# Optimization experiments

Hardware: AMD Instinct MI355X
Metric: run time of the kernel (lower is better)

Reference implementation:

```python
import math
import jax, jax.numpy as jnp
from jax import lax
import numpy as np

D_MODEL = 2048
BATCH = 1
SEQ = 8192
DEPTH = 4

BRANCH_WIDTH = 1024
N_BRANCH = 3
DIL_PAIRS = ((128, 1), (512, 4), (2048, 16))
N_DIL_GROUPS = 3
A_HEADS = 8
A_HEAD_DIM = 128
HY_BANDS = 16
HY_EMB_DIM = 1 + 2 * HY_BANDS
HY_FFN = 64
HY_ORDER = 2
HY_SHORT = 3
HY_TARGET = 1e-2
HY_FAST_PCT = 0.3
HY_SLOW_PCT = 1.5
C_HEADS = 8
C_QK_DIM = 64
C_V_DIM = 128
Q_BLOCK = 128
N_BUCKETS = 32
REL_MAX_DIST = 1024
N_BIAS_HEADS = N_DIL_GROUPS * A_HEADS + C_HEADS
NORM_EPS = 1e-6
NEG = -1e30

A_QKV_COLS = N_DIL_GROUPS * 3 * A_HEADS * A_HEAD_DIM
B_IN_COLS = (HY_ORDER + 1) * BRANCH_WIDTH
C_QKV_COLS = 2 * 2 * C_HEADS * C_QK_DIM + C_HEADS * C_V_DIM
MERGE_COLS = N_BRANCH * D_MODEL
COL_SIZES = (A_QKV_COLS, BRANCH_WIDTH, B_IN_COLS, BRANCH_WIDTH, C_QKV_COLS, BRANCH_WIDTH, MERGE_COLS)
IN_COLS = int(sum(COL_SIZES))
SPLITS = [int(s) for s in np.cumsum(COL_SIZES)[:-1]]


def rms_norm(x, g):
    xf = x.astype(jnp.float32)
    y = xf * lax.rsqrt(jnp.mean(xf * xf, axis=-1, keepdims=True) + NORM_EPS)
    return (y * g.astype(jnp.float32)).astype(x.dtype)


def t5_bucket(rel):
    nb = N_BUCKETS // 2
    max_exact = nb // 2
    ret = (rel > 0).astype(jnp.int32) * nb
    n = jnp.abs(rel)
    nf = jnp.maximum(n, 1).astype(jnp.float32)
    large = max_exact + (jnp.log(nf / max_exact) / math.log(REL_MAX_DIST / max_exact) * (nb - max_exact)).astype(jnp.int32)
    large = jnp.minimum(large, nb - 1)
    return ret + jnp.where(n < max_exact, n, large)


def dilated_group(q, k, v, bias_tab, dil, reach):
    B, S, H, hd = q.shape
    n = S // dil
    blk = reach
    nb = -(-n // blk)
    n_pad = nb * blk

    def split_res(t):
        return t.reshape(B, n, dil, H, hd).transpose(0, 2, 3, 1, 4)

    qs, ks, vs = split_res(q), split_res(k), split_res(v)
    qb = jnp.pad(qs, ((0, 0), (0, 0), (0, 0), (0, n_pad - n), (0, 0))).reshape(B, dil, H, nb, blk, hd)

    def band(t):
        tp = jnp.pad(t, ((0, 0), (0, 0), (0, 0), (blk, n_pad - n + blk), (0, 0)))
        tb = tp.reshape(B, dil, H, nb + 2, blk, hd)
        return jnp.concatenate([tb[:, :, :, :-2], tb[:, :, :, 1:-1], tb[:, :, :, 2:]], axis=4)

    kb, vb = band(ks), band(vs)
    t_idx = jnp.arange(blk)[:, None]
    u_idx = jnp.arange(3 * blk)[None, :]
    rel = u_idx - blk - t_idx
    m_k = jnp.arange(nb)[:, None, None] * blk - blk + u_idx
    valid = (jnp.abs(rel) <= reach)[None] & (m_k >= 0) & (m_k < n)
    bias = bias_tab[t5_bucket(rel * dil)].astype(jnp.float32).transpose(2, 0, 1)
    scale = 1.0 / math.sqrt(hd)
    logits = jnp.einsum('bdhnqc,bdhnkc->bdhnqk', qb, kb, preferred_element_type=jnp.float32) * scale
    logits = jnp.where(valid[None, None, None], logits + bias[None, None, :, None], NEG)
    lse = jax.nn.logsumexp(logits, axis=-1)
    p = jnp.exp(logits - lse[..., None])
    o = jnp.einsum('bdhnqk,bdhnkc->bdhnqc', p.astype(v.dtype), vb)
    o = o.reshape(B, dil, H, n_pad, hd)[:, :, :, :n].transpose(0, 3, 1, 2, 4).reshape(B, S, H, hd)
    lse = lse.reshape(B, dil, H, n_pad)[..., :n].transpose(0, 3, 1, 2).reshape(B, S, H)
    return o, lse


def diff_attention(q, k, v, lam, bias_tab):
    B, S, H, _, dq = q.shape
    nqb = S // Q_BLOCK
    qb = q.reshape(B, nqb, Q_BLOCK, H, 2, dq).transpose(1, 0, 2, 3, 4, 5)
    kpos = jnp.arange(S)
    scale = 1.0 / math.sqrt(dq)

    def one_block(args):
        qblk, bi = args
        qpos = bi * Q_BLOCK + jnp.arange(Q_BLOCK)
        bias = bias_tab[t5_bucket(kpos[None, :] - qpos[:, None])].astype(jnp.float32).transpose(2, 0, 1)
        logits = jnp.einsum('bqhcd,bkhcd->bhcqk', qblk, k, preferred_element_type=jnp.float32) * scale
        p = jax.nn.softmax(logits + bias[None, :, None], axis=-1)
        a = p[:, :, 0] - lam * p[:, :, 1]
        return jnp.einsum('bhqk,bkhd->bqhd', a.astype(v.dtype), v)

    o = lax.map(one_block, (qb, jnp.arange(nqb)))
    return o.transpose(1, 0, 2, 3, 4).reshape(B, S, H, v.shape[-1])


def short_conv(u, w):
    C = u.shape[-1]
    pad = HY_SHORT // 2
    return lax.conv_general_dilated(u, w[:, None, :].astype(u.dtype), window_strides=(1,), padding=((pad, pad),),
                                    dimension_numbers=('NWC', 'WIO', 'NWC'), feature_group_count=C)


def hyena_filters(L, w1, b1, freq, w2, b2, w3):
    f32 = jnp.float32
    t = jnp.linspace(0.0, 1.0, L, dtype=f32)[:, None]
    w = 2.0 * math.pi * jnp.arange(L, dtype=f32)[:, None] / L
    fb = jnp.linspace(1e-4, HY_BANDS - 1, HY_BANDS, dtype=f32)[None]
    z = jnp.concatenate([t, jnp.cos(fb * w), -jnp.sin(fb * w)], axis=-1)
    freq = freq.astype(f32)
    hid = jnp.sin(freq[0] * (z @ w1.astype(f32) + b1.astype(f32)))
    hid = jnp.sin(freq[1] * (hid @ w2.astype(f32) + b2.astype(f32)))
    h = (hid @ w3.astype(f32)).reshape(L, HY_ORDER, 2, BRANCH_WIDTH)
    max_decay = math.log(HY_TARGET) / HY_FAST_PCT
    min_decay = math.log(HY_TARGET) / HY_SLOW_PCT
    deltas = jnp.linspace(min_decay, max_decay, BRANCH_WIDTH, dtype=f32)
    decay = jnp.exp(-t * jnp.abs(deltas)[None])
    return h * decay[:, None, None, :]


def fft_conv(z, h):
    L = z.shape[1]
    n = 2 * L
    Z = jnp.fft.rfft(z, n=n, axis=1)
    Hf = jnp.fft.rfft(h, n=n, axis=0)
    return jnp.fft.irfft(Z * Hf[None], n=n, axis=1)[:, :L]


def bidir_long_conv(z, h_fwd, h_bwd, skip):
    zf = z.astype(jnp.float32)
    y = fft_conv(zf, h_fwd) + jnp.flip(fft_conv(jnp.flip(zf, 1), h_bwd), 1) + skip.astype(jnp.float32) * zf
    return y.astype(z.dtype)


def setup_inputs(seed: int = 0) -> dict:
    key = jax.random.key(seed)
    ks = jax.random.split(key, 20)
    f32 = jnp.float32
    nrm = lambda k, shape, s: jax.random.normal(k, shape, f32) * s
    return {
        "x": nrm(ks[0], (BATCH, SEQ, D_MODEL), 1.0),
        "norm_g": 1.0 + nrm(ks[1], (DEPTH, D_MODEL), 0.02),
        "final_g": 1.0 + nrm(ks[2], (D_MODEL,), 0.02),
        "w_in": nrm(ks[3], (DEPTH, D_MODEL, IN_COLS), D_MODEL ** -0.5),
        "merge_b": nrm(ks[4], (DEPTH, N_BRANCH, D_MODEL), 0.02),
        "rel_bias": nrm(ks[5], (N_BUCKETS, N_BIAS_HEADS), 0.2),
        "hy_conv": nrm(ks[6], (DEPTH, HY_SHORT, B_IN_COLS), HY_SHORT ** -0.5),
        "hy_w1": nrm(ks[7], (DEPTH, HY_EMB_DIM, HY_FFN), HY_EMB_DIM ** -0.5),
        "hy_b1": nrm(ks[8], (DEPTH, HY_FFN), 0.1),
        "hy_freq": 1.0 + nrm(ks[9], (DEPTH, 2, HY_FFN), 0.05),
        "hy_w2": nrm(ks[10], (DEPTH, HY_FFN, HY_FFN), HY_FFN ** -0.5),
        "hy_b2": nrm(ks[11], (DEPTH, HY_FFN), 0.1),
        "hy_w3": nrm(ks[12], (DEPTH, HY_FFN, HY_ORDER * 2 * BRANCH_WIDTH), 0.05 * HY_FFN ** -0.5),
        "hy_skip": nrm(ks[13], (DEPTH, HY_ORDER, BRANCH_WIDTH), 0.5),
        "diff_lam": nrm(ks[14], (DEPTH, 4, C_QK_DIM), 0.1),
        "diff_g": 1.0 + nrm(ks[15], (DEPTH, C_V_DIM), 0.02),
        "w_proj": nrm(ks[16], (DEPTH, N_BRANCH, BRANCH_WIDTH, D_MODEL), BRANCH_WIDTH ** -0.5),
        "w_out": nrm(ks[17], (DEPTH, D_MODEL, D_MODEL), D_MODEL ** -0.5),
    }


def reference(x, norm_g, final_g, w_in, merge_b, rel_bias, hy_conv, hy_w1, hy_b1, hy_freq, hy_w2, hy_b2, hy_w3,
              hy_skip, diff_lam, diff_g, w_proj, w_out):
    B, S, _ = x.shape
    W = BRANCH_WIDTH
    for l in range(DEPTH):
        h = rms_norm(x, norm_g[l])
        proj = h @ w_in[l]
        a_qkv, a_gate, b_in, b_gate, c_qkv, c_gate, merge = jnp.split(proj, SPLITS, axis=-1)

        a_qkv = a_qkv.reshape(B, S, N_DIL_GROUPS, 3, A_HEADS, A_HEAD_DIM)
        outs, lses = [], []
        for g, (win, dil) in enumerate(DIL_PAIRS):
            o_g, lse_g = dilated_group(a_qkv[:, :, g, 0], a_qkv[:, :, g, 1], a_qkv[:, :, g, 2],
                                       rel_bias[:, g * A_HEADS:(g + 1) * A_HEADS], dil, win // (2 * dil))
            outs.append(o_g)
            lses.append(lse_g)
        wts = jax.nn.softmax(jnp.stack(lses), axis=0)
        a_out = jnp.einsum('gbsh,gbshd->bshd', wts, jnp.stack(outs).astype(jnp.float32)).astype(x.dtype)
        a_out = a_out.reshape(B, S, W) * jax.nn.silu(a_gate)

        u = short_conv(b_in, hy_conv[l])
        v, x1, x2 = jnp.split(u, 3, axis=-1)
        filt = hyena_filters(S, hy_w1[l], hy_b1[l], hy_freq[l], hy_w2[l], hy_b2[l], hy_w3[l])
        z = v
        for o, gate in enumerate((x1, x2)):
            z = gate * bidir_long_conv(z, filt[:, o, 0], filt[:, o, 1], hy_skip[l, o])
        b_out = z * jax.nn.silu(b_gate)

        qk_w = 2 * C_HEADS * C_QK_DIM
        cq = c_qkv[..., :qk_w].reshape(B, S, C_HEADS, 2, C_QK_DIM)
        ck = c_qkv[..., qk_w:2 * qk_w].reshape(B, S, C_HEADS, 2, C_QK_DIM)
        cv = c_qkv[..., 2 * qk_w:].reshape(B, S, C_HEADS, C_V_DIM)
        lam_init = 0.8 - 0.6 * math.exp(-0.3 * l)
        dl = diff_lam[l].astype(jnp.float32)
        lam = jnp.exp(jnp.sum(dl[0] * dl[1])) - jnp.exp(jnp.sum(dl[2] * dl[3])) + lam_init
        c_o = diff_attention(cq, ck, cv, lam, rel_bias[:, N_DIL_GROUPS * A_HEADS:])
        c_o = rms_norm(c_o, diff_g[l]) * (1.0 - lam_init)
        c_out = c_o.reshape(B, S, W) * jax.nn.silu(c_gate)

        branches = jnp.stack([a_out, b_out, c_out], axis=2)
        proj_b = jnp.einsum('bsnw,nwd->bsnd', branches, w_proj[l])
        gates = jax.nn.sigmoid(merge.reshape(B, S, N_BRANCH, D_MODEL) + merge_b[l])
        y = jnp.sum(gates * proj_b, axis=2)
        x = x + y @ w_out[l]
    return rms_norm(x, final_g)
```

## Files before the change

### kernel.hip

```cpp
#include <hip/hip_runtime.h>
#include <hip/hip_cooperative_groups.h>
#include <cstdio>
namespace cg = cooperative_groups;
#define DI __device__ __forceinline__
#define LAS __attribute__((address_space(3)))
typedef unsigned short bf16_t;
typedef short bf16x8 __attribute__((ext_vector_type(8)));
typedef short s16x4 __attribute__((ext_vector_type(4)));
typedef float f32x4 __attribute__((ext_vector_type(4)));
typedef float f32x16 __attribute__((ext_vector_type(16)));
typedef float f32x2 __attribute__((ext_vector_type(2)));
typedef float cf __attribute__((ext_vector_type(2)));
typedef __bf16 bf16x2n __attribute__((ext_vector_type(2)));
typedef unsigned u32x2 __attribute__((ext_vector_type(2)));
typedef unsigned u32x4 __attribute__((ext_vector_type(4)));

DI unsigned pk2(float lo, float hi) { f32x2 v = {lo, hi}; return __builtin_bit_cast(unsigned, __builtin_convertvector(v, bf16x2n)); }
DI float bflo(unsigned u) { return __uint_as_float(u << 16); }
DI float bfhi(unsigned u) { return __uint_as_float(u & 0xffff0000u); }
DI float silu_f(float x) { return x * __builtin_amdgcn_rcpf(1.0f + __expf(-x)); }
DI float sigm_f(float x) { return __builtin_amdgcn_rcpf(1.0f + __expf(-x)); }

DI int tidx() { int t = threadIdx.x; asm volatile("" : "+v"(t)); return t; }

// ... 589 lines not shown
    constexpr int M = 1 << LOGM, q = M >> 2;
#pragma unroll 8
    for (int t = tid; t < 4096; t += NTHR) {
        const int j = t & (q - 1), base = (t >> (LOGM - 2)) * M + j;
        const hc w1 = htwidc((float)j * (1.0f / M)), w2 = hcmul(w1, w1), w3 = hcmul(w2, w1);
        constexpr int QP = (q >= 256) ? (q + (q >> 4) + (q >> 8)) : ((q == 16) ? 17 : 1);
        LAS hc* xp = X + XI(base);
        hc b0 = xp[0], b1 = hcmul(xp[QP], w1), b2 = hcmul(xp[2 * QP], w2), b3 = hcmul(xp[3 * QP], w3);
        hinv4(b0, b1, b2, b3);
        xp[0] = b0; xp[QP] = b1; xp[2 * QP] = b2; xp[3 * QP] = b3;
    }
}
template <int LOGM> DI void hfwd16(hc (&v)[16], int j) {
    constexpr int M = 1 << LOGM, q = M >> 4;
#pragma unroll
    for (int n = 0; n < 4; ++n) {
        hfwd4(v[n], v[n + 4], v[n + 8], v[n + 12]);
        const hc w1 = htwid((float)(j + n * q) * (1.0f / M)), w2 = hcmul(w1, w1), w3 = hcmul(w2, w1);
        v[n + 4] = hcmul(v[n + 4], w1); v[n + 8] = hcmul(v[n + 8], w2); v[n + 12] = hcmul(v[n + 12], w3);
    }
    const hc u1 = htwid((float)j * (4.0f / M)), u2 = hcmul(u1, u1), u3 = hcmul(u2, u1);
#pragma unroll
    for (int m = 0; m < 4; ++m) {
        hfwd4(v[4 * m], v[4 * m + 1], v[4 * m + 2], v[4 * m + 3]);
        v[4 * m + 1] = hcmul(v[4 * m + 1], u1); v[4 * m + 2] = hcmul(v[4 * m + 2], u2); v[4 * m + 3] = hcmul(v[4 * m + 3], u3);
    }
}
template <int LOGM> DI void hinv16(hc (&v)[16], int j) {
    constexpr int M = 1 << LOGM, q = M >> 4;
    const hc u1 = htwidc((float)j * (4.0f / M)), u2 = hcmul(u1, u1), u3 = hcmul(u2, u1);
#pragma unroll
    for (int m = 0; m < 4; ++m) {
        v[4 * m + 1] = hcmul(v[4 * m + 1], u1); v[4 * m + 2] = hcmul(v[4 * m + 2], u2); v[4 * m + 3] = hcmul(v[4 * m + 3], u3);
        hinv4(v[4 * m], v[4 * m + 1], v[4 * m + 2], v[4 * m + 3]);
    }
#pragma unroll
    for (int n = 0; n < 4; ++n) {
        const hc w1 = htwidc((float)(j + n * q) * (1.0f / M)), w2 = hcmul(w1, w1), w3 = hcmul(w2, w1);
        v[n + 4] = hcmul(v[n + 4], w1); v[n + 8] = hcmul(v[n + 8], w2); v[n + 12] = hcmul(v[n + 12], w3);
        hinv4(v[n], v[n + 4], v[n + 8], v[n + 12]);
    }
}
template <int LOGM, bool FWD> DI void h_r16_pass(LAS hc* X, int tid) {
    asm volatile("" : "+v"(tid));
    constexpr int M = 1 << LOGM, q = M >> 4;
#pragma unroll
    for (int t = tid; t < 1024; t += NTHR) {
        const int j = t & (q - 1), base = (t >> (LOGM - 4)) * M + j;
        constexpr int QP = (q >= 256) ? (q + (q >> 4) + (q >> 8)) : ((q == 16) ? 17 : 1);
        LAS hc* xp = X + XI(base);
        hc v[16];
#pragma unroll
        for (int n = 0; n < 16; ++n) v[n] = xp[n * QP];
        if (FWD) hfwd16<LOGM>(v, j); else hinv16<LOGM>(v, j);
#pragma unroll
        for (int n = 0; n < 16; ++n) xp[n * QP] = v[n];
    }
}
DI void fft_conv_h(LAS hc* X, const f32x4* spec, int tid) {
    hfwd_r4_pass<14>(X, tid); __syncthreads();
    h_r16_pass<12, true>(X, tid); __syncthreads();
    h_r16_pass<8, true>(X, tid); __syncthreads();
    h_r16_pass<4, true>(X, tid); __syncthreads();
#pragma unroll 8
    for (int r = 0; r < 16; ++r) {
        const int k = tid + NTHR * r; const int pp = rev4(k);
        const f32x4 sp = spec[k]; const cf P = (cf){sp[0], sp[1]} * 256.0f, Mq = (cf){sp[2], sp[3]} * 256.0f;
        const hc zh = X[XI(pp)]; const cf z = (cf){(float)zh.x, (float)zh.y};
        if (k == 0) { const cf y = cmul(z, P) + cmul((cf){z.x, -z.y}, Mq); X[XI(pp)] = (hc){(_Float16)y.x, (_Float16)y.y}; }
        else { const int pm = rev4(16384 - k); const hc zmh = X[XI(pm)]; const cf zm = (cf){(float)zmh.x, (float)zmh.y};
            const cf y = cmul(z, P) + cmul((cf){zm.x, -zm.y}, Mq);
            const cf t = cmul((cf){zm.x, -zm.y}, P) + cmul(z, Mq);
            X[XI(pp)] = (hc){(_Float16)y.x, (_Float16)y.y}; X[XI(pm)] = (hc){(_Float16)t.x, (_Float16)(-t.y)}; }
    }
    if (tid == 0) { const int pp = rev4(8192); const f32x4 sp = spec[8192]; const hc zh = X[XI(pp)]; const cf z = (cf){(float)zh.x, (float)zh.y};
        const cf y = (cmul(z, (cf){sp[0], sp[1]}) + cmul((cf){z.x, -z.y}, (cf){sp[2], sp[3]})) * 256.0f; X[XI(pp)] = (hc){(_Float16)y.x, (_Float16)y.y}; }
    __syncthreads();
    h_r16_pass<4, false>(X, tid); __syncthreads();
    h_r16_pass<8, false>(X, tid); __syncthreads();
    h_r16_pass<12, false>(X, tid); __syncthreads();
    hinv_r4_pass<14>(X, tid); __syncthreads();
}

DI void spectra_item(const Params& p, int item, LAS unsigned char* lds) {
    int tid = tidx(); asm volatile("" : "+v"(tid));
    const int l = item >> 10, o = (item >> 9) & 1, pr = item & 511, a = 2 * pr;
    LAS hc* X = (LAS hc*)lds; LAS float* aux = (LAS float*)(lds + LDS_MAIN);
    const float mind = -3.0701134573253943f, maxd = -15.350567286626972f;
    const float da = fabsf(mind + (float)a * ((maxd - mind) / 1023.0f)), db = fabsf(mind + (float)(a + 1) * ((maxd - mind) / 1023.0f));
    const float ska = p.in[I_HYSKIP][(l * 2 + o) * 1024 + a], skb = p.in[I_HYSKIP][(l * 2 + o) * 1024 + a + 1];
    const float* tf = (const float*)(p.ws + WS_TT) + ((size_t)l * 4096 + (o * 2 + 0) * 1024 + a) * S;
    const float* tb = (const float*)(p.ws + WS_TT) + ((size_t)l * 4096 + (o * 2 + 1) * 1024 + a) * S;
#pragma unroll 16
    for (int rr = 0; rr < 16; ++rr) {
        const int i = tid + NTHR * rr;
        const float ti = (float)i / 8191.0f; const float ea = __expf(-ti * da), eb = __expf(-ti * db);
        const float fa = tf[i] * ea, fb = tf[S + i] * eb, ba = tb[i] * ea, bb = tb[S + i] * eb;
        if (i == 0) { X[XI(0)] = (hc){(_Float16)((fa + ba + ska) * 256.0f), (_Float16)((fb + bb + skb) * 256.0f)}; X[XI(8192)] = (hc){(_Float16)0.f, (_Float16)0.f}; }
        else { X[XI(i)] = (hc){(_Float16)(fa * 256.0f), (_Float16)(fb * 256.0f)}; X[XI(16384 - i)] = (hc){(_Float16)(ba * 256.0f), (_Float16)(bb * 256.0f)}; }
    }
    __syncthreads();
    hfwd_r4_pass<14>(X, tid); __syncthreads();
    h_r16_pass<12, true>(X, tid); __syncthreads();
    h_r16_pass<8, true>(X, tid); __syncthreads();
    h_r16_pass<4, true>(X, tid); __syncthreads();
    f32x4* spec = (f32x4*)(p.ws + WS_SPEC) + (size_t)item * SPEC_STRIDE;
    const float sc = 0.5f / 16384.0f / 256.0f;
    for (int r = 0; r < 17; ++r) {
        const int k = tid + NTHR * r; if (k > 8192) break;
        const hc Fh = X[XI(rev4(k))], Fmh = X[XI(rev4((16384 - k) & 16383))]; const cf F = (cf){(float)Fh.x, (float)Fh.y}, Fm = (cf){(float)Fmh.x, (float)Fmh.y};
        const cf Fc = (cf){Fm.x, -Fm.y};
        const cf Ha = (F + Fc) * 0.5f, tt = (F - Fc) * 0.5f; const cf Hb = (cf){tt.y, -tt.x};
        const cf P = (Ha + Hb) * sc, Mq = (Ha - Hb) * sc;
        spec[k] = (f32x4){P.x, P.y, Mq.x, Mq.y};
    }
    __syncthreads();
}

DI float conv3(const float* row, int t, float w0, float w1, float w2) {
    const float c = row[t]; float pv = row[t > 0 ? t - 1 : 0], nx = row[t < S - 1 ? t + 1 : S - 1];
    pv = t > 0 ? pv : 0.f; nx = t < S - 1 ? nx : 0.f;
    return w0 * pv + w1 * c + w2 * nx;
}
DI void hyena_item(const Params& p, int l, int pr, LAS unsigned char* lds) {
    int tid = tidx(); asm volatile("" : "+v"(tid)); const int a = 2 * pr;
    LAS hc* X = (LAS hc*)lds;
    const float* bint = (const float*)(p.ws + WS_BINT);
    const float* cw = p.in[I_HYCONV] + (size_t)l * 3 * 3072;
    float w[3][2][3];
#pragma unroll
    for (int wh = 0; wh < 3; ++wh)
#pragma unroll
        for (int c = 0; c < 2; ++c)
#pragma unroll
            for (int k = 0; k < 3; ++k) w[wh][c][k] = cw[k * 3072 + wh * 1024 + a + c];
    const f32x4* spec = (const f32x4*)(p.ws + WS_SPEC);
    const hc hzero = (hc){(_Float16)0.f, (_Float16)0.f};
#pragma unroll 8
    for (int r = 0; r < 16; ++r) { const int t = tid + NTHR * r;
        const float va = conv3(bint + (size_t)a * S, t, w[0][0][0], w[0][0][1], w[0][0][2]), vb = conv3(bint + (size_t)(a + 1) * S, t, w[0][1][0], w[0][1][1], w[0][1][2]);
        X[XI(t)] = (hc){(_Float16)(va * 0.25f), (_Float16)(vb * 0.25f)};
        X[XI(t + 8192)] = hzero; }
    __syncthreads();
    fft_conv_h(X, spec + (size_t)((l * 2 + 0) * 512 + pr) * SPEC_STRIDE, tid);
#pragma unroll 8
    for (int r = 0; r < 16; ++r) { const int t = tid + NTHR * r; const hc y = X[XI(t)];
        const float za = (float)y.x * (1.0f / 64.0f) * conv3(bint + (size_t)(1024 + a) * S, t, w[1][0][0], w[1][0][1], w[1][0][2]);
        const float zb = (float)y.y * (1.0f / 64.0f) * conv3(bint + (size_t)(1024 + a + 1) * S, t, w[1][1][0], w[1][1][1], w[1][1][2]);
        X[XI(t)] = (hc){(_Float16)(za * 0.25f), (_Float16)(zb * 0.25f)};
        X[XI(t + 8192)] = hzero; }
    __syncthreads();
    fft_conv_h(X, spec + (size_t)((l * 2 + 1) * 512 + pr) * SPEC_STRIDE, tid);
    float* z2t = (float*)(p.ws + WS_Z2T);
#pragma unroll 8
    for (int r = 0; r < 16; ++r) { const int t = tid + NTHR * r; const hc y = X[XI(t)];
        z2t[(size_t)a * S + t] = (float)y.x * (1.0f / 64.0f) * conv3(bint + (size_t)(2048 + a) * S, t, w[2][0][0], w[2][0][1], w[2][0][2]);
        z2t[(size_t)(a + 1) * S + t] = (float)y.y * (1.0f / 64.0f) * conv3(bint + (size_t)(2048 + a + 1) * S, t, w[2][1][0], w[2][1][1], w[2][1][2]); }
    __syncthreads();
}
DI void phase_rmsnorm(const float* x, const float* g, bf16_t* hout, float* fout) {
    const int tid = tidx(), wave = tid >> 6, lane = tid & 63;
    const int gw = blockIdx.x * NWAVES + wave, ngw = gridDim.x * NWAVES;
    for (int row = gw; row < S; row += 2 * ngw) {
        const int row2 = row + ngw;
        const bool has2 = row2 < S;
        const f32x4* xr = (const f32x4*)(x + (size_t)row * D) + lane;
        const f32x4* xr2 = (const f32x4*)(x + (size_t)(has2 ? row2 : row) * D) + lane;
        f32x4 v[8], v2[8]; float s = 0.f, s2 = 0.f;
#pragma unroll
        for (int j = 0; j < 8; ++j) { v[j] = xr[64 * j]; v2[j] = xr2[64 * j]; }
#pragma unroll
        for (int j = 0; j < 8; ++j) { s += (v[j][0] * v[j][0] + v[j][1] * v[j][1]) + (v[j][2] * v[j][2] + v[j][3] * v[j][3]); s2 += (v2[j][0] * v2[j][0] + v2[j][1] * v2[j][1]) + (v2[j][2] * v2[j][2] + v2[j][3] * v2[j][3]); }
        const float rstd = rsqrtf(wave_sum(s) * (1.0f / D) + 1e-6f), rstd2 = rsqrtf(wave_sum(s2) * (1.0f / D) + 1e-6f);
#pragma unroll
        for (int j = 0; j < 8; ++j) { const f32x4 gg = ((const f32x4*)g)[lane + 64 * j]; const f32x4 y = v[j] * rstd * gg, y2 = v2[j] * rstd2 * gg;
            if (hout) { u32x2 o = {pk2(y[0], y[1]), pk2(y[2], y[3])}; ((u32x2*)(hout + (size_t)row * D))[lane + 64 * j] = o;
                if (has2) { u32x2 o2 = {pk2(y2[0], y2[1]), pk2(y2[2], y2[3])}; ((u32x2*)(hout + (size_t)row2 * D))[lane + 64 * j] = o2; } }
            else { ((f32x4*)(fout + (size_t)row * D))[lane + 64 * j] = y; if (has2) ((f32x4*)(fout + (size_t)row2 * D))[lane + 64 * j] = y2; } }
    }
}

constexpr int KROW = 144, KBUF = 64 * KROW, VBUF = 128 * KROW;
DI void softmax_half(f32x16& s, const LAS float* btab, int k0, int q0w, int r, int hh, float cs, float& m, float& lsum, f32x16 (&O)[4]) {
    const int q = q0w + r;
    const int relmin = k0 - q0w - 31, relmax = k0 + 31 - q0w;
    float bc = 0.f, csx = cs;
    if (relmin >= 1024 || relmax <= -1024) { bc = btab[relmin >= 1024 ? 2048 : 0]; }
    else {
        if (relmin >= -1024 && relmax <= 1024) {
            const LAS float* bp = btab + (k0 - q + 1024 + 4 * hh);
#pragma unroll
            for (int i = 0; i < 16; ++i) s[i] = s[i] * cs + bp[(i & 3) + 8 * (i >> 2)];
        } else {
#pragma unroll
            for (int i = 0; i < 16; ++i) { const int rel = k0 + crow(i, hh) - q; const int i0 = min(max(rel, -1024), 1024) + 1024; s[i] = s[i] * cs + btab[i0]; }
        }
        csx = 1.0f;
    }
    float mx = s[0];
#pragma unroll
    for (int i = 1; i < 16; ++i) mx = fmaxf(mx, s[i]);
    mx = mx * csx + bc;
    mx = fmaxf(mx, __shfl_xor(mx, 32));
    if (__any(mx > m + 8.0f)) {
        const float mnew = fmaxf(m, mx), alpha = __builtin_amdgcn_exp2f(m - mnew);
        m = mnew; lsum *= alpha;
#pragma unroll
        for (int db = 0; db < 4; ++db) O[db] *= alpha;
    }
    const float c2 = bc - m;
    float rs0 = 0.f, rs1 = 0.f;
#pragma unroll
    for (int i = 0; i < 16; i += 2) { s[i] = __builtin_amdgcn_exp2f(s[i] * csx + c2); s[i + 1] = __builtin_amdgcn_exp2f(s[i + 1] * csx + c2); rs0 += s[i]; rs1 += s[i + 1]; }
    lsum += rs0 + rs1;
}
constexpr int K3BUF = 64 * 128, V3BUF = 128 * 128;
DI void dstage_k(const bf16_t* kgl, LAS unsigned char* dst, int wave, int lane) {
    const int row = 8 * wave + (lane >> 3), gseg = (lane & 7) ^ ((row >> 1) & 7);
    __builtin_amdgcn_global_load_lds((const unsigned*)(kgl + (size_t)row * 256 + gseg * 8), (LAS unsigned*)(dst + wave * 1024), 16, 0, 0);
}
DI void dstage_v(const bf16_t* vgl, LAS unsigned char* dst, int wave, int lane) {
#pragma unroll
    for (int k = 0; k < 2; ++k) { const int ii = 2 * wave + k, row = 8 * ii + (lane >> 3), gseg = (lane & 7) ^ ((row >> 1) & 7);
        __builtin_amdgcn_global_load_lds((const unsigned*)(vgl + (size_t)row * S + gseg * 8), (LAS unsigned*)(dst + ii * 1024), 16, 0, 0); }
}
DI void sm_max_phase(f32x16& s, const LAS float* btab, int k0, int q0w, int r, int hh, float cs, float& m, float& lsum, f32x16 (&O)[4], float& csx, float& c2) {
    const int q = q0w + r;
    const int relmin = k0 - q0w - 31, relmax = k0 + 31 - q0w;
    float bc = 0.f; csx = cs;
    if (relmin >= 1024 || relmax <= -1024) { bc = btab[relmin >= 1024 ? 2048 : 0]; }
    else {
        if (relmin >= -1024 && relmax <= 1024) {
            const LAS float* bp = btab + (k0 - q + 1024 + 4 * hh);
#pragma unroll
            for (int i = 0; i < 16; ++i) s[i] = s[i] * cs + bp[(i & 3) + 8 * (i >> 2)];
        } else {
#pragma unroll
            for (int i = 0; i < 16; ++i) { const int rel = k0 + crow(i, hh) - q; const int i0 = min(max(rel, -1024), 1024) + 1024; s[i] = s[i] * cs + btab[i0]; }
        }
        csx = 1.0f;
// ... 235 lines not shown
#pragma unroll
        for (int u = 0; u < 4; ++u) { const int idx = idx0 + u * gridDim.x * NTHR; const int pos = idx >> 8, c4 = idx & 255, h = c4 >> 5, col = c4 * 4;
            l0[u] = lse[((size_t)0 * S + pos) * 8 + h]; l1[u] = lse[((size_t)1 * S + pos) * 8 + h]; l2[u] = lse[((size_t)2 * S + pos) * 8 + h];
            o0[u] = *(const f32x4*)(oa + ((size_t)0 * S + pos) * 1024 + col); o1[u] = *(const f32x4*)(oa + ((size_t)1 * S + pos) * 1024 + col); o2[u] = *(const f32x4*)(oa + ((size_t)2 * S + pos) * 1024 + col);
            gt[u] = *(const u32x2*)(proj + PIDX(pos, C_AGATE + col)); }
#pragma unroll
        for (int u = 0; u < 4; ++u) { const int idx = idx0 + u * gridDim.x * NTHR; const int pos = idx >> 8, c4 = idx & 255, col = c4 * 4;
            const float mx = fmaxf(l0[u], fmaxf(l1[u], l2[u]));
            const float w0 = __builtin_amdgcn_exp2f(l0[u] - mx), w1 = __builtin_amdgcn_exp2f(l1[u] - mx), w2 = __builtin_amdgcn_exp2f(l2[u] - mx);
            const float inv = __builtin_amdgcn_rcpf(w0 + w1 + w2);
            const f32x4 o = (o0[u] * w0 + o1[u] * w1 + o2[u] * w2) * inv;
            u32x2 ov = {pk2(o[0] * silu_f(bflo(gt[u][0])), o[1] * silu_f(bfhi(gt[u][0]))), pk2(o[2] * silu_f(bflo(gt[u][1])), o[3] * silu_f(bfhi(gt[u][1])))};
            *(u32x2*)(aout + (size_t)pos * 1024 + col) = ov; }
    }
    LAS float* tile = (LAS float*)lds;
    const float* z2t = (const float*)(p.ws + WS_Z2T);
    for (int it0 = blockIdx.x * 4; it0 < 128 * 16; it0 += gridDim.x * 4) {
        __syncthreads();
        f32x4 v[4][2];
#pragma unroll
        for (int u = 0; u < 4; ++u) { const int it = it0 + u, t0 = (it >> 4) * 64, c0 = (it & 15) * 64;
#pragma unroll
            for (int k = 0; k < 2; ++k) { const int e = tid + NTHR * k; const int ci = e >> 4, t4 = (e & 15) * 4; v[u][k] = *(const f32x4*)(z2t + (size_t)(c0 + ci) * S + t0 + t4); } }
#pragma unroll
        for (int u = 0; u < 4; ++u)
#pragma unroll
            for (int k = 0; k < 2; ++k) { const int e = tid + NTHR * k; const int ci = e >> 4, t4 = (e & 15) * 4; LAS float* d = tile + u * 4160 + ci * 65 + t4;
                d[0] = v[u][k][0]; d[1] = v[u][k][1]; d[2] = v[u][k][2]; d[3] = v[u][k][3]; }
        __syncthreads();
        u32x2 gt[4][2];
#pragma unroll
        for (int u = 0; u < 4; ++u) { const int it = it0 + u, t0 = (it >> 4) * 64, c0 = (it & 15) * 64;
#pragma unroll
            for (int k = 0; k < 2; ++k) { const int e = tid + NTHR * k; const int ti = e >> 4, cc = (e & 15) * 4; gt[u][k] = *(const u32x2*)(proj + PIDX(t0 + ti, C_BGATE + c0 + cc)); } }
#pragma unroll
        for (int u = 0; u < 4; ++u) { const int it = it0 + u, t0 = (it >> 4) * 64, c0 = (it & 15) * 64;
#pragma unroll
            for (int k = 0; k < 2; ++k) { const int e = tid + NTHR * k; const int ti = e >> 4, cc = (e & 15) * 4; const LAS float* sp = tile + u * 4160 + cc * 65 + ti;
                const float y0 = sp[0] * silu_f(bflo(gt[u][k][0])), y1 = sp[65] * silu_f(bfhi(gt[u][k][0]));
                const float y2 = sp[130] * silu_f(bflo(gt[u][k][1])), y3 = sp[195] * silu_f(bfhi(gt[u][k][1]));
                u32x2 ov = {pk2(y0, y1), pk2(y2, y3)};
                *(u32x2*)(bout + (size_t)(t0 + ti) * 1024 + c0 + cc) = ov; } }
    }
    __syncthreads();
}

#ifndef REP_GEMMIN
#define REP_GEMMIN 1
#endif
#ifndef REP_DIFF
#define REP_DIFF 1
#endif
#ifndef REP_HYENA
#define REP_HYENA 1
#endif
#ifndef REP_MIXA
#define REP_MIXA 1
#endif
#ifndef REP_PRO
#define REP_PRO 1
#endif
#ifndef REP_SPEC
#define REP_SPEC 1
#endif
#ifndef REP_MISC
#define REP_MISC 1
#endif
#ifndef REP_PROJ
#define REP_PROJ 1
#endif
constexpr int NPH = 3 + 6 * DEPTH + 1;
typedef const Params __attribute__((address_space(4)))* ParamsK;
DI Params ldp(ParamsK pc) {
    asm volatile("" : "+s"(pc));
    Params q;
#pragma unroll
    for (int i = 0; i < 18; ++i) q.in[i] = pc->in[i];
    q.out = pc->out; q.ws = pc->ws; q.ph_lo = pc->ph_lo; q.ph_hi = pc->ph_hi;
    return q;
}
DI void run_phase(ParamsK pc, int ph, LAS unsigned char* lds) {
    if (ph == 0) { for (int rep = 0; rep < REP_PRO; ++rep) { const Params p = ldp(pc); phase_prologue(p, lds); __syncthreads(); } return; }
    if (ph == 1) { const Params p = ldp(pc); phase_tgen(p); return; }
    if (ph == 2) { for (int rep = 0; rep < REP_SPEC; ++rep) { const Params p = ldp(pc); for (int it = blockIdx.x; it < DEPTH * 2 * 512; it += gridDim.x) spectra_item(p, it, lds); } return; }
    if (ph == NPH - 1) { const Params p = ldp(pc); phase_rmsnorm((const float*)(p.ws + WS_X), p.in[I_FINALG], nullptr, p.out); return; }
    const int l = (ph - 3) / 6, sp = (ph - 3) % 6;
    if (sp == 0) { for (int rep = 0; rep < REP_MISC; ++rep) { const Params p = ldp(pc); phase_rmsnorm((l == 0) ? p.in[I_X] : (const float*)(p.ws + WS_X), p.in[I_NORMG] + l * D, (bf16_t*)(p.ws + WS_H), nullptr); } return; }
    if (sp == 1) {
        const Params p = ldp(pc);
        pg8::Gemm g{(const bf16_t*)(p.ws + WS_H), (const bf16_t*)(p.ws + WS_WIN) + (size_t)l * NIN * D, S, NIN, D};
        pg8::StaticOrder so; so.init(S, NIN, gridDim.x, blockIdx.x);
        EpiIn e{(bf16_t*)(p.ws + WS_PROJ), (bf16_t*)(p.ws + WS_VTA), (bf16_t*)(p.ws + WS_VTC), (float*)(p.ws + WS_BINT), lds + 131072};
#pragma unroll 1
        for (int rep = 0; rep < REP_GEMMIN; ++rep) { pg8::gemm_phase(lds, g, so, e); __syncthreads(); }
        return;
    }
    if (sp == 2) {
#pragma unroll 1
        for (int it = blockIdx.x; it < 256 + 512 + 768; it += gridDim.x) {
            int l2 = l; asm volatile("" : "+s"(l2));
            const Params p = ldp(pc);
            if (it < 256) { for (int rep = 0; rep < REP_DIFF; ++rep) diffattn_item(p, l2, it, lds); }
            else if (it < 768) { for (int rep = 0; rep < REP_HYENA; ++rep) hyena_item(p, l2, it - 256, lds); }
            else {
                const int tid2 = tidx(), wi0 = (it - 768) * NWAVES, g = wi0 >> 11, h = (wi0 & 2047) >> 8;
                LAS float* tb = (LAS float*)lds;
                __syncthreads();
                if (tid2 < 192) { const int rel = tid2 - 95; float v = 0.f;
                    if (rel >= -64 && rel <= 64) v = ((const float*)(p.ws + WS_BIAS))[(g * 8 + h) * 2049 + min(max(rel << (2 * g), -1024), 1024) + 1024];
                    tb[tid2] = v; }
                __syncthreads();
                for (int rep = 0; rep < REP_MIXA; ++rep) mixA_wave_item(p, wi0 + (tid2 >> 6), tid2 & 63, tb);
            }
        }
        return;
    }
    if (sp == 3) { for (int rep = 0; rep < REP_MISC; ++rep) { const Params p = ldp(pc); phase_post(p, lds); } return; }
    if (sp == 4) {
#pragma unroll 1
        for (int rep = 0; rep < REP_PROJ; ++rep) {
            const Params p = ldp(pc);
            pg8::Gemm g{(const bf16_t*)(p.ws + WS_BR), (const bf16_t*)(p.ws + WS_WPR) + (size_t)(l * 3) * D * 1024, 3 * S, 3 * D, 1024};
            ProjOrder po; po.so.init(S, D, gridDim.x, blockIdx.x);
            EpiProj e{(const bf16_t*)(p.ws + WS_PROJ), p.in[I_MERGEB] + (size_t)l * 3 * D, (float*)(p.ws + WS_YF), (bf16_t*)(p.ws + WS_YB)};
            pg8::gemm_phase(lds, g, po, e);
            __syncthreads();
        }
        return;
    }
    {
        const Params p = ldp(pc);
        pg8::Gemm g{(const bf16_t*)(p.ws + WS_YB), (const bf16_t*)(p.ws + WS_WOUT) + (size_t)l * D * D, S, D, D};
        pg8::StaticOrder so; so.init(S, D, gridDim.x, blockIdx.x);
        EpiOut e{(l == 0) ? p.in[I_X] : (const float*)(p.ws + WS_X), (float*)(p.ws + WS_X)};
#pragma unroll 1
        for (int rep = 0; rep < ((l == 0) ? REP_MISC : 1); ++rep) { pg8::gemm_phase(lds, g, so, e); __syncthreads(); }
    }
}


#define XB_TMO      128
#define XB_XCNT(j)  (256  + 64 * (j))
#define XB_XSUB(j)  (1280 + 64 * (j))
#define XB_XGEN(j)  (2304 + 64 * (j))
#define XB_TOP      3328
#define XB_TOPGEN   3392
#define XCD_BAR_WORDS 3456
#define XB_SPIN_CAP (1u << 18)
DI unsigned xb_ld(unsigned* p)              { return __hip_atomic_load(p, __ATOMIC_RELAXED, __HIP_MEMORY_SCOPE_AGENT); }
DI unsigned xb_add(unsigned* p, unsigned v) { return __hip_atomic_fetch_add(p, v, __ATOMIC_RELAXED, __HIP_MEMORY_SCOPE_AGENT); }
DI unsigned xb_xcc_id() { return (unsigned)__builtin_amdgcn_s_getreg((3 << 11) | 20) & 0xFu; }
#define XB_SPIN(cond, bar) do { unsigned _sp = 0; while (cond) { __builtin_amdgcn_s_sleep(1); \
    if ((++_sp & 255u) == 0u) { if (xb_ld(&(bar)[XB_TMO])) break; if (_sp > XB_SPIN_CAP) { atomicAdd(&(bar)[XB_TMO], 1u); break; } } } } while (0)
struct XcdBarrier { unsigned* bar; unsigned x; volatile LAS unsigned* st; };
DI XcdBarrier xcd_barrier_post(unsigned* bar, volatile LAS unsigned* st) {
    XcdBarrier b; b.bar = bar; b.x = xb_xcc_id(); b.st = st;
    if (threadIdx.x == 0) (void)xb_add(&bar[XB_XCNT(b.x)], 1u);
    return b;
}
DI void xcd_barrier_complete(unsigned* bar, unsigned x, unsigned& nloc, unsigned& nx) {
    const unsigned G = gridDim.x * gridDim.y * gridDim.z;
    unsigned sum, cnt, mine, sp = 0u;
    for (;;) {
        sum = 0u; cnt = 0u; mine = 0u;
#pragma unroll
        for (unsigned j = 0; j < 16; ++j) { const unsigned c = xb_ld(&bar[XB_XCNT(j)]); sum += c; cnt += (c > 0u) ? 1u : 0u; mine = (j == x) ? c : mine; }
        if (sum == G) break;
        __builtin_amdgcn_s_sleep(1);
        if ((++sp & 255u) == 0u) { if (xb_ld(&bar[XB_TMO])) break; if (sp > XB_SPIN_CAP) { atomicAdd(&bar[XB_TMO], 1u); break; } }
    }
    nloc = mine > 0u ? mine : 1u; nx = cnt > 0u ? cnt : 1u;
}
DI void xcd_barrier(const XcdBarrier& b) {
    asm volatile("s_waitcnt vmcnt(0)" ::: "memory");
    __syncthreads();
    if (threadIdx.x == 0) {
        unsigned* bar = b.bar;
        __builtin_amdgcn_s_waitcnt(0);
        unsigned nloc = b.st[0], nx = b.st[1];
        if (nloc == 0u) { xcd_barrier_complete(bar, b.x, nloc, nx); b.st[0] = nloc; b.st[1] = nx; }
        const unsigned old = xb_add(&bar[XB_XSUB(b.x)], 1u);
        const unsigned gen = old / nloc;
        if (old + 1u == (gen + 1u) * nloc) {
            __builtin_amdgcn_fence(__ATOMIC_RELEASE, "agent");
            asm volatile("s_waitcnt vmcnt(0)" ::: "memory");
            const unsigned og = xb_add(&bar[XB_TOP], 1u);
            const unsigned tg = og / nx;
            if (og + 1u == (tg + 1u) * nx) xb_add(&bar[XB_TOPGEN], 1u);
// ... 64 lines not shown
```

Measured before the change: 8.388 ms.

## Process four Hyena channels per work item with dual interleaved FFT buffers

```diff
diff --git a/kernel.hip b/kernel.hip
--- a/kernel.hip
+++ b/kernel.hip
@@ -695,37 +695,161 @@
     hinv_r4_pass<14>(X, tid); __syncthreads();
 }
 
-DI void spectra_item(const Params& p, int item, LAS unsigned char* lds) {
+template <int LOGM> DI void hfwd_r4_pass2(LAS hc* X0, LAS hc* X1, int tid) {
+    asm volatile("" : "+v"(tid));
+    constexpr int M = 1 << LOGM, q = M >> 2;
+#pragma unroll 4
+    for (int t = tid; t < 4096; t += NTHR) {
+        const int j = t & (q - 1), base = (t >> (LOGM - 2)) * M + j;
+        constexpr int QP = (q >= 256) ? (q + (q >> 4) + (q >> 8)) : ((q == 16) ? 17 : 1);
+        const int xo = XI(base);
+        LAS hc* xp = X0 + xo; LAS hc* yp = X1 + xo;
+        hc a0 = xp[0], a1 = xp[QP], a2 = xp[2 * QP], a3 = xp[3 * QP], b0 = yp[0], b1 = yp[QP], b2 = yp[2 * QP], b3 = yp[3 * QP];
+        hfwd4(a0, a1, a2, a3); hfwd4(b0, b1, b2, b3);
+        const hc w1 = htwid((float)j * (1.0f / M)), w2 = hcmul(w1, w1), w3 = hcmul(w2, w1);
+        xp[0] = a0; xp[QP] = hcmul(a1, w1); xp[2 * QP] = hcmul(a2, w2); xp[3 * QP] = hcmul(a3, w3);
+        yp[0] = b0; yp[QP] = hcmul(b1, w1); yp[2 * QP] = hcmul(b2, w2); yp[3 * QP] = hcmul(b3, w3);
+    }
+}
+template <int LOGM> DI void hinv_r4_pass2(LAS hc* X0, LAS hc* X1, int tid) {
+    asm volatile("" : "+v"(tid));
+    constexpr int M = 1 << LOGM, q = M >> 2;
+#pragma unroll 4
+    for (int t = tid; t < 4096; t += NTHR) {
+        const int j = t & (q - 1), base = (t >> (LOGM - 2)) * M + j;
+        const hc w1 = htwidc((float)j * (1.0f / M)), w2 = hcmul(w1, w1), w3 = hcmul(w2, w1);
+        constexpr int QP = (q >= 256) ? (q + (q >> 4) + (q >> 8)) : ((q == 16) ? 17 : 1);
+        const int xo = XI(base);
+        LAS hc* xp = X0 + xo; LAS hc* yp = X1 + xo;
+        hc a0 = xp[0], a1 = hcmul(xp[QP], w1), a2 = hcmul(xp[2 * QP], w2), a3 = hcmul(xp[3 * QP], w3);
+        hc b0 = yp[0], b1 = hcmul(yp[QP], w1), b2 = hcmul(yp[2 * QP], w2), b3 = hcmul(yp[3 * QP], w3);
+        hinv4(a0, a1, a2, a3); hinv4(b0, b1, b2, b3);
+        xp[0] = a0; xp[QP] = a1; xp[2 * QP] = a2; xp[3 * QP] = a3;
+        yp[0] = b0; yp[QP] = b1; yp[2 * QP] = b2; yp[3 * QP] = b3;
+    }
+}
+template <int LOGM> DI void hfwd16x2(hc (&v)[16], hc (&u)[16], int j) {
+    constexpr int M = 1 << LOGM, q = M >> 4;
+#pragma unroll
+    for (int n = 0; n < 4; ++n) {
+        hfwd4(v[n], v[n + 4], v[n + 8], v[n + 12]); hfwd4(u[n], u[n + 4], u[n + 8], u[n + 12]);
+        const hc w1 = htwid((float)(j + n * q) * (1.0f / M)), w2 = hcmul(w1, w1), w3 = hcmul(w2, w1);
+        v[n + 4] = hcmul(v[n + 4], w1); v[n + 8] = hcmul(v[n + 8], w2); v[n + 12] = hcmul(v[n + 12], w3);
+        u[n + 4] = hcmul(u[n + 4], w1); u[n + 8] = hcmul(u[n + 8], w2); u[n + 12] = hcmul(u[n + 12], w3);
+    }
+    const hc u1 = htwid((float)j * (4.0f / M)), u2 = hcmul(u1, u1), u3 = hcmul(u2, u1);
+#pragma unroll
+    for (int m = 0; m < 4; ++m) {
+        hfwd4(v[4 * m], v[4 * m + 1], v[4 * m + 2], v[4 * m + 3]); hfwd4(u[4 * m], u[4 * m + 1], u[4 * m + 2], u[4 * m + 3]);
+        v[4 * m + 1] = hcmul(v[4 * m + 1], u1); v[4 * m + 2] = hcmul(v[4 * m + 2], u2); v[4 * m + 3] = hcmul(v[4 * m + 3], u3);
+        u[4 * m + 1] = hcmul(u[4 * m + 1], u1); u[4 * m + 2] = hcmul(u[4 * m + 2], u2); u[4 * m + 3] = hcmul(u[4 * m + 3], u3);
+    }
+}
+template <int LOGM> DI void hinv16x2(hc (&v)[16], hc (&u)[16], int j) {
+    constexpr int M = 1 << LOGM, q = M >> 4;
+    const hc u1 = htwidc((float)j * (4.0f / M)), u2 = hcmul(u1, u1), u3 = hcmul(u2, u1);
+#pragma unroll
+    for (int m = 0; m < 4; ++m) {
+        v[4 * m + 1] = hcmul(v[4 * m + 1], u1); v[4 * m + 2] = hcmul(v[4 * m + 2], u2); v[4 * m + 3] = hcmul(v[4 * m + 3], u3);
+        u[4 * m + 1] = hcmul(u[4 * m + 1], u1); u[4 * m + 2] = hcmul(u[4 * m + 2], u2); u[4 * m + 3] = hcmul(u[4 * m + 3], u3);
+        hinv4(v[4 * m], v[4 * m + 1], v[4 * m + 2], v[4 * m + 3]); hinv4(u[4 * m], u[4 * m + 1], u[4 * m + 2], u[4 * m + 3]);
+    }
+#pragma unroll
+    for (int n = 0; n < 4; ++n) {
+        const hc w1 = htwidc((float)(j + n * q) * (1.0f / M)), w2 = hcmul(w1, w1), w3 = hcmul(w2, w1);
+        v[n + 4] = hcmul(v[n + 4], w1); v[n + 8] = hcmul(v[n + 8], w2); v[n + 12] = hcmul(v[n + 12], w3);
+        u[n + 4] = hcmul(u[n + 4], w1); u[n + 8] = hcmul(u[n + 8], w2); u[n + 12] = hcmul(u[n + 12], w3);
+        hinv4(v[n], v[n + 4], v[n + 8], v[n + 12]); hinv4(u[n], u[n + 4], u[n + 8], u[n + 12]);
+    }
+}
+template <int LOGM, bool FWD> DI void h_r16_pass2(LAS hc* X0, LAS hc* X1, int tid) {
+    asm volatile("" : "+v"(tid));
+    constexpr int M = 1 << LOGM, q = M >> 4;
+#pragma unroll 1
+    for (int t = tid; t < 1024; t += NTHR) {
+        const int j = t & (q - 1), base = (t >> (LOGM - 4)) * M + j;
+        constexpr int QP = (q >= 256) ? (q + (q >> 4) + (q >> 8)) : ((q == 16) ? 17 : 1);
+        const int xo = XI(base);
+        LAS hc* xp = X0 + xo; LAS hc* yp = X1 + xo;
+        hc v[16], u[16];
+#pragma unroll
+        for (int n = 0; n < 16; ++n) { v[n] = xp[n * QP]; u[n] = yp[n * QP]; }
+        if (FWD) hfwd16x2<LOGM>(v, u, j); else hinv16x2<LOGM>(v, u, j);
+#pragma unroll
+        for (int n = 0; n < 16; ++n) { xp[n * QP] = v[n]; yp[n * QP] = u[n]; }
+    }
+}
+DI void pw_h(LAS hc* X, const f32x4* spec, int tid) {
+#pragma unroll 8
+    for (int r = 0; r < 16; ++r) {
+        const int k = tid + NTHR * r; const int pp = rev4(k);
+        const f32x4 sp = spec[k]; const cf P = (cf){sp[0], sp[1]} * 256.0f, Mq = (cf){sp[2], sp[3]} * 256.0f;
+        const hc zh = X[XI(pp)]; const cf z = (cf){(float)zh.x, (float)zh.y};
+        if (k == 0) { const cf y = cmul(z, P) + cmul((cf){z.x, -z.y}, Mq); X[XI(pp)] = (hc){(_Float16)y.x, (_Float16)y.y}; }
+        else { const int pm = rev4(16384 - k); const hc zmh = X[XI(pm)]; const cf zm = (cf){(float)zmh.x, (float)zmh.y};
+            const cf y = cmul(z, P) + cmul((cf){zm.x, -zm.y}, Mq);
+            const cf t = cmul((cf){zm.x, -zm.y}, P) + cmul(z, Mq);
+            X[XI(pp)] = (hc){(_Float16)y.x, (_Float16)y.y}; X[XI(pm)] = (hc){(_Float16)t.x, (_Float16)(-t.y)}; }
+    }
+    if (tid == 0) { const int pp = rev4(8192); const f32x4 sp = spec[8192]; const hc zh = X[XI(pp)]; const cf z = (cf){(float)zh.x, (float)zh.y};
+        const cf y = (cmul(z, (cf){sp[0], sp[1]}) + cmul((cf){z.x, -z.y}, (cf){sp[2], sp[3]})) * 256.0f; X[XI(pp)] = (hc){(_Float16)y.x, (_Float16)y.y}; }
+}
+DI void fft_conv_h2(LAS hc* X0, LAS hc* X1, const f32x4* spec0, const f32x4* spec1, int tid) {
+    hfwd_r4_pass2<14>(X0, X1, tid); __syncthreads();
+    h_r16_pass2<12, true>(X0, X1, tid); __syncthreads();
+    h_r16_pass2<8, true>(X0, X1, tid); __syncthreads();
+    h_r16_pass2<4, true>(X0, X1, tid); __syncthreads();
+    pw_h(X0, spec0, tid); pw_h(X1, spec1, tid);
+    __syncthreads();
+    h_r16_pass2<4, false>(X0, X1, tid); __syncthreads();
+    h_r16_pass2<8, false>(X0, X1, tid); __syncthreads();
+    h_r16_pass2<12, false>(X0, X1, tid); __syncthreads();
+    hinv_r4_pass2<14>(X0, X1, tid); __syncthreads();
+}
+
+DI void spectra_item(const Params& p, int ditem, LAS unsigned char* lds) {
     int tid = tidx(); asm volatile("" : "+v"(tid));
-    const int l = item >> 10, o = (item >> 9) & 1, pr = item & 511, a = 2 * pr;
-    LAS hc* X = (LAS hc*)lds; LAS float* aux = (LAS float*)(lds + LDS_MAIN);
+    const int l = ditem >> 9, o = (ditem >> 8) & 1, d = ditem & 255, a = 4 * d;
+    LAS hc* X0 = (LAS hc*)lds; LAS hc* X1 = X0 + 17472;
     const float mind = -3.0701134573253943f, maxd = -15.350567286626972f;
-    const float da = fabsf(mind + (float)a * ((maxd - mind) / 1023.0f)), db = fabsf(mind + (float)(a + 1) * ((maxd - mind) / 1023.0f));
-    const float ska = p.in[I_HYSKIP][(l * 2 + o) * 1024 + a], skb = p.in[I_HYSKIP][(l * 2 + o) * 1024 + a + 1];
+    float dec[4], sk[4];
+#pragma unroll
+    for (int c = 0; c < 4; ++c) { dec[c] = fabsf(mind + (float)(a + c) * ((maxd - mind) / 1023.0f)); sk[c] = p.in[I_HYSKIP][(l * 2 + o) * 1024 + a + c]; }
     const float* tf = (const float*)(p.ws + WS_TT) + ((size_t)l * 4096 + (o * 2 + 0) * 1024 + a) * S;
     const float* tb = (const float*)(p.ws + WS_TT) + ((size_t)l * 4096 + (o * 2 + 1) * 1024 + a) * S;
-#pragma unroll 16
+#pragma unroll 8
     for (int rr = 0; rr < 16; ++rr) {
         const int i = tid + NTHR * rr;
-        const float ti = (float)i / 8191.0f; const float ea = __expf(-ti * da), eb = __expf(-ti * db);
-        const float fa = tf[i] * ea, fb = tf[S + i] * eb, ba = tb[i] * ea, bb = tb[S + i] * eb;
-        if (i == 0) { X[XI(0)] = (hc){(_Float16)((fa + ba + ska) * 256.0f), (_Float16)((fb + bb + skb) * 256.0f)}; X[XI(8192)] = (hc){(_Float16)0.f, (_Float16)0.f}; }
-        else { X[XI(i)] = (hc){(_Float16)(fa * 256.0f), (_Float16)(fb * 256.0f)}; X[XI(16384 - i)] = (hc){(_Float16)(ba * 256.0f), (_Float16)(bb * 256.0f)}; }
-    }
-    __syncthreads();
-    hfwd_r4_pass<14>(X, tid); __syncthreads();
-    h_r16_pass<12, true>(X, tid); __syncthreads();
-    h_r16_pass<8, true>(X, tid); __syncthreads();
-    h_r16_pass<4, true>(X, tid); __syncthreads();
-    f32x4* spec = (f32x4*)(p.ws + WS_SPEC) + (size_t)item * SPEC_STRIDE;
+        const float ti = (float)i / 8191.0f;
+        float f[4], b[4];
+#pragma unroll
+        for (int c = 0; c < 4; ++c) { const float e = __expf(-ti * dec[c]) * 256.0f; f[c] = tf[(size_t)c * S + i] * e; b[c] = tb[(size_t)c * S + i] * e; }
+        if (i == 0) {
+            X0[XI(0)] = (hc){(_Float16)(f[0] + b[0] + sk[0] * 256.0f), (_Float16)(f[1] + b[1] + sk[1] * 256.0f)}; X1[XI(0)] = (hc){(_Float16)(f[2] + b[2] + sk[2] * 256.0f), (_Float16)(f[3] + b[3] + sk[3] * 256.0f)};
+            X0[XI(8192)] = (hc){(_Float16)0.f, (_Float16)0.f}; X1[XI(8192)] = (hc){(_Float16)0.f, (_Float16)0.f};
+        } else {
+            X0[XI(i)] = (hc){(_Float16)f[0], (_Float16)f[1]}; X1[XI(i)] = (hc){(_Float16)f[2], (_Float16)f[3]};
+            X0[XI(16384 - i)] = (hc){(_Float16)b[0], (_Float16)b[1]}; X1[XI(16384 - i)] = (hc){(_Float16)b[2], (_Float16)b[3]};
+        }
+    }
+    __syncthreads();
+    hfwd_r4_pass2<14>(X0, X1, tid); __syncthreads();
+    h_r16_pass2<12, true>(X0, X1, tid); __syncthreads();
+    h_r16_pass2<8, true>(X0, X1, tid); __syncthreads();
+    h_r16_pass2<4, true>(X0, X1, tid); __syncthreads();
     const float sc = 0.5f / 16384.0f / 256.0f;
-    for (int r = 0; r < 17; ++r) {
-        const int k = tid + NTHR * r; if (k > 8192) break;
-        const hc Fh = X[XI(rev4(k))], Fmh = X[XI(rev4((16384 - k) & 16383))]; const cf F = (cf){(float)Fh.x, (float)Fh.y}, Fm = (cf){(float)Fmh.x, (float)Fmh.y};
-        const cf Fc = (cf){Fm.x, -Fm.y};
-        const cf Ha = (F + Fc) * 0.5f, tt = (F - Fc) * 0.5f; const cf Hb = (cf){tt.y, -tt.x};
-        const cf P = (Ha + Hb) * sc, Mq = (Ha - Hb) * sc;
-        spec[k] = (f32x4){P.x, P.y, Mq.x, Mq.y};
+#pragma unroll
+    for (int half = 0; half < 2; ++half) {
+        LAS hc* X = half ? X1 : X0;
+        f32x4* spec = (f32x4*)(p.ws + WS_SPEC) + (size_t)((l * 2 + o) * 512 + 2 * d + half) * SPEC_STRIDE;
+        for (int r = 0; r < 17; ++r) {
+            const int k = tid + NTHR * r; if (k > 8192) break;
+            const hc Fh = X[XI(rev4(k))], Fmh = X[XI(rev4((16384 - k) & 16383))]; const cf F = (cf){(float)Fh.x, (float)Fh.y}, Fm = (cf){(float)Fmh.x, (float)Fmh.y};
+            const cf Fc = (cf){Fm.x, -Fm.y};
+            const cf Ha = (F + Fc) * 0.5f, tt = (F - Fc) * 0.5f; const cf Hb = (cf){tt.y, -tt.x};
+            const cf P = (Ha + Hb) * sc, Mq = (Ha - Hb) * sc;
+            spec[k] = (f32x4){P.x, P.y, Mq.x, Mq.y};
+        }
     }
     __syncthreads();
 }
@@ -735,40 +859,51 @@
     pv = t > 0 ? pv : 0.f; nx = t < S - 1 ? nx : 0.f;
     return w0 * pv + w1 * c + w2 * nx;
 }
-DI void hyena_item(const Params& p, int l, int pr, LAS unsigned char* lds) {
-    int tid = tidx(); asm volatile("" : "+v"(tid)); const int a = 2 * pr;
-    LAS hc* X = (LAS hc*)lds;
+DI void hyena_item(const Params& p, int l, int dpr, LAS unsigned char* lds) {
+    int tid = tidx(); asm volatile("" : "+v"(tid)); const int a = 4 * dpr;
+    LAS hc* X0 = (LAS hc*)lds; LAS hc* X1 = X0 + 17472;
     const float* bint = (const float*)(p.ws + WS_BINT);
     const float* cw = p.in[I_HYCONV] + (size_t)l * 3 * 3072;
-    float w[3][2][3];
-#pragma unroll
-    for (int wh = 0; wh < 3; ++wh)
-#pragma unroll
-        for (int c = 0; c < 2; ++c)
-#pragma unroll
-            for (int k = 0; k < 3; ++k) w[wh][c][k] = cw[k * 3072 + wh * 1024 + a + c];
     const f32x4* spec = (const f32x4*)(p.ws + WS_SPEC);
     const hc hzero = (hc){(_Float16)0.f, (_Float16)0.f};
-#pragma unroll 8
+    float w[4][3];
+#pragma unroll
+    for (int c = 0; c < 4; ++c)
+#pragma unroll
+        for (int k = 0; k < 3; ++k) w[c][k] = cw[k * 3072 + 0 * 1024 + a + c];
+#pragma unroll 4
     for (int r = 0; r < 16; ++r) { const int t = tid + NTHR * r;
-        const float va = conv3(bint + (size_t)a * S, t, w[0][0][0], w[0][0][1], w[0][0][2]), vb = conv3(bint + (size_t)(a + 1) * S, t, w[0][1][0], w[0][1][1], w[0][1][2]);
-        X[XI(t)] = (hc){(_Float16)(va * 0.25f), (_Float16)(vb * 0.25f)};
-        X[XI(t + 8192)] = hzero; }
-    __syncthreads();
-    fft_conv_h(X, spec + (size_t)((l * 2 + 0) * 512 + pr) * SPEC_STRIDE, tid);
-#pragma unroll 8
-    for (int r = 0; r < 16; ++r) { const int t = tid + NTHR * r; const hc y = X[XI(t)];
-        const float za = (float)y.x * (1.0f / 64.0f) * conv3(bint + (size_t)(1024 + a) * S, t, w[1][0][0], w[1][0][1], w[1][0][2]);
-        const float zb = (float)y.y * (1.0f / 64.0f) * conv3(bint + (size_t)(1024 + a + 1) * S, t, w[1][1][0], w[1][1][1], w[1][1][2]);
-        X[XI(t)] = (hc){(_Float16)(za * 0.25f), (_Float16)(zb * 0.25f)};
-        X[XI(t + 8192)] = hzero; }
-    __syncthreads();
-    fft_conv_h(X, spec + (size_t)((l * 2 + 1) * 512 + pr) * SPEC_STRIDE, tid);
+        float v[4];
+#pragma unroll
+        for (int c = 0; c < 4; ++c) v[c] = conv3(bint + (size_t)(a + c) * S, t, w[c][0], w[c][1], w[c][2]) * 0.25f;
+        X0[XI(t)] = (hc){(_Float16)v[0], (_Float16)v[1]}; X1[XI(t)] = (hc){(_Float16)v[2], (_Float16)v[3]};
+        X0[XI(t + 8192)] = hzero; X1[XI(t + 8192)] = hzero; }
+    __syncthreads();
+    fft_conv_h2(X0, X1, spec + (size_t)((l * 2 + 0) * 512 + 2 * dpr) * SPEC_STRIDE, spec + (size_t)((l * 2 + 0) * 512 + 2 * dpr + 1) * SPEC_STRIDE, tid);
+#pragma unroll
+    for (int c = 0; c < 4; ++c)
+#pragma unroll
+        for (int k = 0; k < 3; ++k) w[c][k] = cw[k * 3072 + 1 * 1024 + a + c];
+#pragma unroll 4
+    for (int r = 0; r < 16; ++r) { const int t = tid + NTHR * r; const hc y0 = X0[XI(t)], y1 = X1[XI(t)];
+        const float yv[4] = {(float)y0.x, (float)y0.y, (float)y1.x, (float)y1.y};
+        float z[4];
+#pragma unroll
+        for (int c = 0; c < 4; ++c) z[c] = yv[c] * (1.0f / 64.0f) * conv3(bint + (size_t)(1024 + a + c) * S, t, w[c][0], w[c][1], w[c][2]) * 0.25f;
+        X0[XI(t)] = (hc){(_Float16)z[0], (_Float16)z[1]}; X1[XI(t)] = (hc){(_Float16)z[2], (_Float16)z[3]};
+        X0[XI(t + 8192)] = hzero; X1[XI(t + 8192)] = hzero; }
+    __syncthreads();
+    fft_conv_h2(X0, X1, spec + (size_t)((l * 2 + 1) * 512 + 2 * dpr) * SPEC_STRIDE, spec + (size_t)((l * 2 + 1) * 512 + 2 * dpr + 1) * SPEC_STRIDE, tid);
+#pragma unroll
+    for (int c = 0; c < 4; ++c)
+#pragma unroll
+        for (int k = 0; k < 3; ++k) w[c][k] = cw[k * 3072 + 2 * 1024 + a + c];
     float* z2t = (float*)(p.ws + WS_Z2T);
-#pragma unroll 8
-    for (int r = 0; r < 16; ++r) { const int t = tid + NTHR * r; const hc y = X[XI(t)];
-        z2t[(size_t)a * S + t] = (float)y.x * (1.0f / 64.0f) * conv3(bint + (size_t)(2048 + a) * S, t, w[2][0][0], w[2][0][1], w[2][0][2]);
-        z2t[(size_t)(a + 1) * S + t] = (float)y.y * (1.0f / 64.0f) * conv3(bint + (size_t)(2048 + a + 1) * S, t, w[2][1][0], w[2][1][1], w[2][1][2]); }
+#pragma unroll 4
+    for (int r = 0; r < 16; ++r) { const int t = tid + NTHR * r; const hc y0 = X0[XI(t)], y1 = X1[XI(t)];
+        const float yv[4] = {(float)y0.x, (float)y0.y, (float)y1.x, (float)y1.y};
+#pragma unroll
+        for (int c = 0; c < 4; ++c) z2t[(size_t)(a + c) * S + t] = yv[c] * (1.0f / 64.0f) * conv3(bint + (size_t)(2048 + a + c) * S, t, w[c][0], w[c][1], w[c][2]); }
     __syncthreads();
 }
 DI void phase_rmsnorm(const float* x, const float* g, bf16_t* hout, float* fout) {
@@ -1170,7 +1305,7 @@
 DI void run_phase(ParamsK pc, int ph, LAS unsigned char* lds) {
     if (ph == 0) { for (int rep = 0; rep < REP_PRO; ++rep) { const Params p = ldp(pc); phase_prologue(p, lds); __syncthreads(); } return; }
     if (ph == 1) { const Params p = ldp(pc); phase_tgen(p); return; }
-    if (ph == 2) { for (int rep = 0; rep < REP_SPEC; ++rep) { const Params p = ldp(pc); for (int it = blockIdx.x; it < DEPTH * 2 * 512; it += gridDim.x) spectra_item(p, it, lds); } return; }
+    if (ph == 2) { for (int rep = 0; rep < REP_SPEC; ++rep) { const Params p = ldp(pc); for (int it = blockIdx.x; it < DEPTH * 2 * 256; it += gridDim.x) spectra_item(p, it, lds); } return; }
     if (ph == NPH - 1) { const Params p = ldp(pc); phase_rmsnorm((const float*)(p.ws + WS_X), p.in[I_FINALG], nullptr, p.out); return; }
     const int l = (ph - 3) / 6, sp = (ph - 3) % 6;
     if (sp == 0) { for (int rep = 0; rep < REP_MISC; ++rep) { const Params p = ldp(pc); phase_rmsnorm((l == 0) ? p.in[I_X] : (const float*)(p.ws + WS_X), p.in[I_NORMG] + l * D, (bf16_t*)(p.ws + WS_H), nullptr); } return; }
@@ -1185,13 +1320,13 @@
     }
     if (sp == 2) {
 #pragma unroll 1
-        for (int it = blockIdx.x; it < 256 + 512 + 768; it += gridDim.x) {
+        for (int it = blockIdx.x; it < 256 + 256 + 768; it += gridDim.x) {
             int l2 = l; asm volatile("" : "+s"(l2));
             const Params p = ldp(pc);
             if (it < 256) { for (int rep = 0; rep < REP_DIFF; ++rep) diffattn_item(p, l2, it, lds); }
-            else if (it < 768) { for (int rep = 0; rep < REP_HYENA; ++rep) hyena_item(p, l2, it - 256, lds); }
+            else if (it < 512) { for (int rep = 0; rep < REP_HYENA; ++rep) hyena_item(p, l2, it - 256, lds); }
             else {
-                const int tid2 = tidx(), wi0 = (it - 768) * NWAVES, g = wi0 >> 11, h = (wi0 & 2047) >> 8;
+                const int tid2 = tidx(), wi0 = (it - 512) * NWAVES, g = wi0 >> 11, h = (wi0 & 2047) >> 8;
                 LAS float* tb = (LAS float*)lds;
                 __syncthreads();
                 if (tid2 < 192) { const int rel = tid2 - 95; float v = 0.f;
```

After: 8.278 ms. Within noise of the previous version (-1.3%).
